# Performance work log

Measured on AMD Instinct MI355X. Metric: run time of the kernel, lower is better.

Reference implementation:

```python
"""Hybrid bidirectional encoder block (1 layer) with parallel gated token-mixer branches.

Inputs:  x (BATCH, SEQ, D_MODEL) float32 plus per-layer parameters stacked on a leading DEPTH axis.
Output:  (BATCH, SEQ, D_MODEL) = final RMSNorm of the residual stream.

Per layer:
  h = RMSNorm(x)
  one combined input projection of h -> columns partitioned into
     mixer A (grid GQA): q (8 heads), k, v (2 kv heads), SiLU gate path (1024)
     mixer B (dilated sliding-window attention): q, k, v for 3 head groups of 4 heads,
              SiLU gate path (512)
     two per-channel merge-gate logits (D_MODEL each, one per branch)
  A: per-head RMS-normalised q/k, 2-D axial rotary (row/col of a GRID_W-wide grid),
     bidirectional dense attention swept in 128-query blocks.
  B: partial rotary (theta 5e5, first quarter of head dims); each head group g uses a
     (window, dilation) pair and attends to keys at offsets 0, +-d, +-2d, ... +-window/2
     (keys gathered by stride); group outputs per head slot are combined with weights
     proportional to their softmax denominators.
  each branch output * SiLU(gate path) -> branch projection to D_MODEL
  merged = sigmoid(gA) * branchA + sigmoid(gB) * branchB -> output projection -> residual add
"""
import jax, jax.numpy as jnp
from jax import lax
import numpy as np

D_MODEL = 2048
BATCH = 4
SEQ = 2048
DEPTH = 1

HEAD_DIM = 128
GRID_W = 64
NORM_EPS = 1e-6
Q_BLOCK = 128

A_Q_HEADS = 8
A_KV_HEADS = 2
A_WIDTH = A_Q_HEADS * HEAD_DIM
A_KV_WIDTH = A_KV_HEADS * HEAD_DIM
AXIAL_THETA = 10000.0

B_PATTERNS = ((128, 1), (512, 4), (2048, 16))
B_GROUPS = len(B_PATTERNS)
B_HEADS_PER_GROUP = 4
B_WIDTH = B_HEADS_PER_GROUP * HEAD_DIM
PARTIAL_ROPE_DIM = HEAD_DIM // 4
ROPE_THETA = 500000.0

IN_SIZES = (A_WIDTH, A_KV_WIDTH, A_KV_WIDTH, A_WIDTH,
            B_GROUPS * B_WIDTH, B_GROUPS * B_WIDTH, B_GROUPS * B_WIDTH, B_WIDTH,
            D_MODEL, D_MODEL)
IN_COLS = sum(IN_SIZES)


def rms_norm(x, g):
    xf = x.astype(jnp.float32)
    y = xf * lax.rsqrt(jnp.mean(xf * xf, axis=-1, keepdims=True) + NORM_EPS)
    return (y * g.astype(jnp.float32)).astype(x.dtype)


def rope_angles(pos, dim, theta):
    expo = jnp.arange(0, dim, 2, dtype=jnp.float32) / dim
    inv_freq = 1.0 / jnp.power(jnp.asarray(theta, jnp.float32), expo)
    ang = pos.astype(jnp.float32)[:, None] * inv_freq[None, :]
    return jnp.cos(ang), jnp.sin(ang)


def apply_rotary(x, cos, sin):
    x1, x2 = jnp.split(x, 2, axis=-1)
    c = cos[None, :, None, :].astype(x.dtype)
    s = sin[None, :, None, :].astype(x.dtype)
    return jnp.concatenate([x1 * c - x2 * s, x1 * s + x2 * c], axis=-1)


def axial_rotary(x, row_id, col_id):
    half = HEAD_DIM // 2
    cr, sr = rope_angles(row_id, half, AXIAL_THETA)
    cc, sc = rope_angles(col_id, half, AXIAL_THETA)
    return jnp.concatenate([apply_rotary(x[..., :half], cr, sr),
                            apply_rotary(x[..., half:], cc, sc)], axis=-1)


def partial_rotary(x, pos):
    c, s = rope_angles(pos, PARTIAL_ROPE_DIM, ROPE_THETA)
    return jnp.concatenate([apply_rotary(x[..., :PARTIAL_ROPE_DIM], c, s),
                            x[..., PARTIAL_ROPE_DIM:]], axis=-1)


def grid_gqa_attention(q, k, v):
    B, S, Hq, D = q.shape
    G = Hq // A_KV_HEADS
    nb = S // Q_BLOCK
    scale = D ** -0.5
    qb = q.reshape(B, nb, Q_BLOCK, A_KV_HEADS, G, D).transpose(1, 0, 2, 3, 4, 5)

    def block(q_blk):
        s = jnp.einsum('bqhgd,bkhd->bhgqk', q_blk, k).astype(jnp.float32) * scale
        p = jax.nn.softmax(s, axis=-1).astype(v.dtype)
        return jnp.einsum('bhgqk,bkhd->bqhgd', p, v)

    o = lax.map(block, qb)
    return o.transpose(1, 0, 2, 3, 4, 5).reshape(B, S, Hq * D)


def dilated_band_attention(q, k, v, dilation, half):
    """Keys at offsets k*dilation, |k| <= half, around each query (self included).
    q/k/v (B,S,H,D) -> output (B,S,H,D), log-denominator (B,S,H) float32."""
    B, S, H, D = q.shape
    L = S // dilation
    C = half
    nblk = -(-L // C)
    Lp = nblk * C
    scale = D ** -0.5

    def by_stride(t):
        return t.reshape(B, L, dilation, H, D).transpose(0, 2, 1, 3, 4)

    qr, kr, vr = by_stride(q), by_stride(k), by_stride(v)
    qr = jnp.pad(qr, ((0, 0), (0, 0), (0, Lp - L), (0, 0), (0, 0)))
    kv_pad = ((0, 0), (0, 0), (C, Lp - L + C), (0, 0), (0, 0))
    kp = jnp.pad(kr, kv_pad).reshape(B, dilation, nblk + 2, C, H, D)
    vp = jnp.pad(vr, kv_pad).reshape(B, dilation, nblk + 2, C, H, D)

    def band(t):
        return jnp.concatenate([t[:, :, :-2], t[:, :, 1:-1], t[:, :, 2:]], axis=3)

    kband, vband = band(kp), band(vp)
    qb = qr.reshape(B, dilation, nblk, C, H, D)

    qi = jnp.arange(C)[:, None]
    kj = jnp.arange(3 * C)[None, :]
    rel = kj - C - qi
    kpos = jnp.arange(nblk)[:, None, None] * C + kj[None] - C
    valid = (jnp.abs(rel) <= half)[None] & (kpos >= 0) & (kpos < L)

    s = jnp.einsum('brnqhe,brnkhe->brnhqk', qb, kband).astype(jnp.float32) * scale
    s = jnp.where(valid[None, None, :, None], s, -1e30)
    m = jnp.max(s, axis=-1, keepdims=True)
    p = jnp.exp(s - m)
    l = jnp.sum(p, axis=-1)
    o = jnp.einsum('brnhqk,brnkhe->brnqhe', p.astype(v.dtype), vband)
    o = o / l.transpose(0, 1, 2, 4, 3)[..., None].astype(o.dtype)
    lse = (m[..., 0] + jnp.log(l)).transpose(0, 1, 2, 4, 3)

    o = o.reshape(B, dilation, Lp, H, D)[:, :, :L].transpose(0, 2, 1, 3, 4).reshape(B, S, H, D)
    lse = lse.reshape(B, dilation, Lp, H)[:, :, :L].transpose(0, 2, 1, 3).reshape(B, S, H)
    return o, lse


def setup_inputs(seed: int = 0) -> dict:
    key = jax.random.key(seed)
    ks = jax.random.split(key, 10)
    f32 = jnp.float32
    x = jax.random.normal(ks[0], (BATCH, SEQ, D_MODEL), f32)
    norm_gain = 1.0 + 0.02 * jax.random.normal(ks[1], (DEPTH, D_MODEL), f32)
    w_in = jax.random.normal(ks[2], (DEPTH, D_MODEL, IN_COLS), f32) * D_MODEL ** -0.5
    q_norm_gain = 1.0 + 0.02 * jax.random.normal(ks[3], (DEPTH, HEAD_DIM), f32)
    k_norm_gain = 1.0 + 0.02 * jax.random.normal(ks[4], (DEPTH, HEAD_DIM), f32)
    merge_gate_bias = 0.01 * jax.random.normal(ks[5], (DEPTH, 2, D_MODEL), f32)
    w_branch_a = jax.random.normal(ks[6], (DEPTH, A_WIDTH, D_MODEL), f32) * A_WIDTH ** -0.5
    w_branch_b = jax.random.normal(ks[7], (DEPTH, B_WIDTH, D_MODEL), f32) * B_WIDTH ** -0.5
    w_out = jax.random.normal(ks[8], (DEPTH, D_MODEL, D_MODEL), f32) * D_MODEL ** -0.5
    final_norm_gain = 1.0 + 0.02 * jax.random.normal(ks[9], (D_MODEL,), f32)
    return {"x": x, "norm_gain": norm_gain, "w_in": w_in, "q_norm_gain": q_norm_gain,
            "k_norm_gain": k_norm_gain, "merge_gate_bias": merge_gate_bias,
            "w_branch_a": w_branch_a, "w_branch_b": w_branch_b, "w_out": w_out,
            "final_norm_gain": final_norm_gain}


def reference(x, norm_gain, w_in, q_norm_gain, k_norm_gain, merge_gate_bias,
              w_branch_a, w_branch_b, w_out, final_norm_gain):
    B, S, _ = x.shape
    rows = S // GRID_W
    row_grid, col_grid = jnp.meshgrid(jnp.arange(rows, dtype=jnp.int32),
                                      jnp.arange(GRID_W, dtype=jnp.int32), indexing='ij')
    row_id, col_id = row_grid.reshape(-1), col_grid.reshape(-1)
    pos = jnp.arange(S, dtype=jnp.int32)
    split_at = [int(c) for c in np.cumsum(IN_SIZES)[:-1]]

    for l in range(DEPTH):
        h = rms_norm(x, norm_gain[l])
        proj = jnp.einsum('bsd,dc->bsc', h, w_in[l])
        qa, ka, va, ga, qb, kb, vb, gb, za, zb = jnp.split(proj, split_at, axis=-1)

        qa = axial_rotary(rms_norm(qa.reshape(B, S, A_Q_HEADS, HEAD_DIM), q_norm_gain[l]), row_id, col_id)
        ka = axial_rotary(rms_norm(ka.reshape(B, S, A_KV_HEADS, HEAD_DIM), k_norm_gain[l]), row_id, col_id)
        va = va.reshape(B, S, A_KV_HEADS, HEAD_DIM)
        ya = grid_gqa_attention(qa, ka, va) * jax.nn.silu(ga)
        pa = jnp.einsum('bsc,cd->bsd', ya, w_branch_a[l])

        nh = B_GROUPS * B_HEADS_PER_GROUP
        qb = partial_rotary(qb.reshape(B, S, nh, HEAD_DIM), pos).reshape(B, S, B_GROUPS, B_HEADS_PER_GROUP, HEAD_DIM)
        kb = partial_rotary(kb.reshape(B, S, nh, HEAD_DIM), pos).reshape(B, S, B_GROUPS, B_HEADS_PER_GROUP, HEAD_DIM)
        vb = vb.reshape(B, S, B_GROUPS, B_HEADS_PER_GROUP, HEAD_DIM)
        outs, lses = [], []
        for g, (window, dilation) in enumerate(B_PATTERNS):
            o_g, lse_g = dilated_band_attention(qb[:, :, g], kb[:, :, g], vb[:, :, g],
                                                dilation, window // (2 * dilation))
            outs.append(o_g)
            lses.append(lse_g)
        wts = jax.nn.softmax(jnp.stack(lses, axis=0), axis=0)
        ob = jnp.sum(wts[..., None].astype(x.dtype) * jnp.stack(outs, axis=0), axis=0)
        yb = ob.reshape(B, S, B_WIDTH) * jax.nn.silu(gb)
        pb = jnp.einsum('bsc,cd->bsd', yb, w_branch_b[l])

        merged = (jax.nn.sigmoid(za + merge_gate_bias[l, 0]) * pa
                  + jax.nn.sigmoid(zb + merge_gate_bias[l, 1]) * pb)
        x = x + jnp.einsum('bsd,de->bse', merged, w_out[l])

    return rms_norm(x, final_norm_gain)
```

## Files before the change

### kernel.hip

```cpp
#include <hip/hip_runtime.h>
#include <cstdio>
#include <cstdint>
#include <cmath>
__device__ __forceinline__ int fresh_lane() { int l; asm volatile("v_mbcnt_lo_u32_b32 %0, -1, 0\n\tv_mbcnt_hi_u32_b32 %0, -1, %0" : "=v"(l)); return l; }
namespace pg8 {
#define PG8_LAS __attribute__((address_space(3)))
typedef unsigned short bf16_t;
typedef short bf16x8 __attribute__((ext_vector_type(8)));
typedef float f32x4 __attribute__((ext_vector_type(4)));
typedef unsigned u32x4 __attribute__((ext_vector_type(4)));
typedef int v4i_t __attribute__((ext_vector_type(4)));
constexpr int BM = 256, BK = 64, HALF = 128, HTB = HALF * BK * 2  , STAGE_BYTES = 8 * HTB, NXCD = 8;

__host__ __device__ __forceinline__ int lds_byte(int r, int c) { const int st = (r >> 4) * 2 + (c >> 5), rr = r & 15, cc = c & 31, ob = rr * 64 + cc * 2; return st * 1024 + (ob ^ (((ob >> 9) & 1) << 5)); }
__host__ __device__ __forceinline__ void stage_rc(int b, int& R, int& C) { const int st = b / 1024, sb = b % 1024, swz = sb ^ (((sb >> 9) & 1) << 5); R = (st >> 1) * 16 + swz / 64; C = (st & 1) * 32 + (swz % 64) / 2; }
__host__ __device__ __forceinline__ int perm32(int rho) { const int n = rho >> 4, i = rho & 15; return 8 * (i >> 2) + 4 * n + (i & 3); }

struct Unit { int pm, pn; };
struct Gemm { const bf16_t* A; const bf16_t* Bt; int M, N, K; };

struct StaticOrder {
    int nM, nN, nwg, G, c, WGM;
    __host__ __device__ void init(int M, int N, int G_, int c_, int wgm = 4) { nM = M / BM; nN = N / BM; nwg = nM * nN; G = G_; c = c_; WGM = wgm; }
    __host__ __device__ bool next(int i, Unit& u) const { const long L = (long)i * G + c; if (L >= nwg) return false; unit_of((int)L, u); return true; }
// ... 56 lines not shown
                        const f32x4 lo = y0 * c - y1 * sn, hi = y0 * sn + y1 * c;
                        bf16_t* p = O + (size_t)row * ldc + pn * BM + bj * HALF + i0;
                        *(unsigned long long*)p = pk4(lo); *(unsigned long long*)(p + 16) = pk4(hi); } }
        } else if (pn >= 30) {
            const int which = pn >= 38 ? 1 : 0, pnz = pn - (which ? 38 : 30);
            const float* bs = bias + which * 2048 + pnz * BM + wc * 32 + 8 * fq;
            bf16_t* dst = (which ? SB : SA) + ((((size_t)(u.pm * 8 + pnz) * 8 + (wr * 4 + wc)) * 16) * 64 + (fq * 16 + fr)) * 8;
#pragma unroll
            for (int bj = 0; bj < 2; ++bj) { const f32x4 b0 = *(const f32x4*)(bs + bj * HALF), b1 = *(const f32x4*)(bs + bj * HALF + 4);
#pragma unroll
                for (int ai = 0; ai < 2; ++ai)
#pragma unroll
                    for (int m = 0; m < 4; ++m) { const f32x4 v0 = (acc[ai][bj][m][0] * sc) + b0, v1 = (acc[ai][bj][m][1] * sc) + b1; float sg[8];
#pragma unroll
                        for (int e = 0; e < 4; ++e) { sg[e] = __builtin_amdgcn_rcpf(1.f + __builtin_amdgcn_exp2f(v0[e] * -1.4426950408889634f)); sg[4 + e] = __builtin_amdgcn_rcpf(1.f + __builtin_amdgcn_exp2f(v1[e] * -1.4426950408889634f)); }
                        u32x4 w; w.x = cvt_pk_bf16(sg[0], sg[1]); w.y = cvt_pk_bf16(sg[2], sg[3]); w.z = cvt_pk_bf16(sg[4], sg[5]); w.w = cvt_pk_bf16(sg[6], sg[7]);
                        __builtin_nontemporal_store(w, (u32x4*)(dst + (ai * 8 + bj * 4 + m) * 512)); } }
        } else {
            const bool act = (pn >= 6 && pn < 10) || pn == 28 || pn == 29;
            const int col0 = pn * BM + wc * 32 + 8 * fq;
#pragma unroll
            for (int ai = 0; ai < 2; ++ai)
#pragma unroll
                for (int m = 0; m < 4; ++m) { bf16_t* rowp = O + (size_t)(row0 + ai * HALF + m * 16) * ldc + col0;
#pragma unroll
                    for (int bj = 0; bj < 2; ++bj) { f32x4 v0 = (acc[ai][bj][m][0] * sc), v1 = (acc[ai][bj][m][1] * sc);
                        if (act) {
#pragma unroll
                            for (int e = 0; e < 4; ++e) { v0[e] = v0[e] * __builtin_amdgcn_rcpf(1.f + __builtin_amdgcn_exp2f(v0[e] * -1.4426950408889634f)); v1[e] = v1[e] * __builtin_amdgcn_rcpf(1.f + __builtin_amdgcn_exp2f(v1[e] * -1.4426950408889634f)); } }
                        u32x4 w; w.x = cvt_pk_bf16(v0[0], v0[1]); w.y = cvt_pk_bf16(v0[2], v0[3]); w.z = cvt_pk_bf16(v1[0], v1[1]); w.w = cvt_pk_bf16(v1[2], v1[3]);
                        *(u32x4*)(rowp + bj * HALF) = w; } }
        }
    }
};
struct EpiMerge2 {
    static constexpr bool PERM = false, AFTER_DRAIN = false, FP8 = false; static constexpr int HOOK_T = 16; static constexpr bool INIT_ACC = false;
    const bf16_t* SA; const bf16_t* SB; bf16_t* O; int ldc;
    __device__ __forceinline__ void mid(f32x4 (&acc)[2][2][4][2], const Unit& u, int wr, int wc, int fr, int fq) const {
        int lane = fq * 16 + fr; asm volatile("" : "+v"(lane));
        const size_t base = ((((size_t)(u.pm * 8 + u.pn) * 8 + (wr * 4 + wc)) * 16) * 64 + lane) * 8;
#pragma unroll
        for (int f = 0; f < 16; ++f) { const int ai = f >> 3, bj = (f >> 2) & 1, m = f & 3;
            const u32x4 a = __builtin_nontemporal_load((const u32x4*)(SA + base + f * 512)), b = *(const u32x4*)(SB + base + f * 512);
            f32x4 r0, r1;
#pragma unroll
            for (int e = 0; e < 4; ++e) { const float q_lo = __uint_as_float(a[e] << 16) * __builtin_amdgcn_rcpf(__uint_as_float(b[e] << 16)), q_hi = __uint_as_float(a[e] & 0xffff0000u) * __builtin_amdgcn_rcpf(__uint_as_float(b[e] & 0xffff0000u));
                if (e < 2) { r0[2 * e] = q_lo; r0[2 * e + 1] = q_hi; } else { r1[2 * e - 4] = q_lo; r1[2 * e - 3] = q_hi; } }
            acc[ai][bj][m][0] *= r0; acc[ai][bj][m][1] *= r1; }
    }
    __device__ __forceinline__ void operator()(const f32x4 (&acc)[2][2][4][2], const Unit& u, int wr, int wc, int fr_, int fq_) const {
        (void)fr_; (void)fq_; const int ln_ = fresh_lane(), fr = ln_ & 15, fq = ln_ >> 4;
        const int lane = fq * 16 + fr, row0 = u.pm * BM + wr * 64 + fr, col0 = u.pn * BM + wc * 32 + 8 * fq;
        const size_t base = ((((size_t)(u.pm * 8 + u.pn) * 8 + (wr * 4 + wc)) * 16) * 64 + lane) * 8;
#pragma unroll
        for (int f = 0; f < 16; ++f) { const int ai = f >> 3, bj = (f >> 2) & 1, m = f & 3;
            const u32x4 b = __builtin_nontemporal_load((const u32x4*)(SB + base + f * 512));
            const f32x4 v0 = acc[ai][bj][m][0], v1 = acc[ai][bj][m][1];
            u32x4 w; w.x = cvt_pk_bf16(v0[0] * __uint_as_float(b[0] << 16), v0[1] * __uint_as_float(b[0] & 0xffff0000u)); w.y = cvt_pk_bf16(v0[2] * __uint_as_float(b[1] << 16), v0[3] * __uint_as_float(b[1] & 0xffff0000u));
            w.z = cvt_pk_bf16(v1[0] * __uint_as_float(b[2] << 16), v1[1] * __uint_as_float(b[2] & 0xffff0000u)); w.w = cvt_pk_bf16(v1[2] * __uint_as_float(b[3] << 16), v1[3] * __uint_as_float(b[3] & 0xffff0000u));
            *(u32x4*)(O + (size_t)(row0 + ai * HALF + m * 16) * ldc + col0 + bj * HALF) = w; }
    }
};
struct EpiResidNorm {
    static constexpr bool PERM = false, AFTER_DRAIN = true, FP8 = false, INIT_ACC = true; static constexpr int HOOK_T = -1;
    const float* base; float* out; int ldc; const float* gain; float* xb; unsigned* cnt; int ntn; float eps;
    __device__ __forceinline__ void init(f32x4 (&acc)[2][2][4][2], const Unit& u, int wr, int wc, int fr, int fq) const {
        const int row0 = u.pm * BM + wr * 64 + fr, col0 = u.pn * BM + wc * 32 + 4 * fq;
#pragma unroll
        for (int ai = 0; ai < 2; ++ai)
#pragma unroll
            for (int m = 0; m < 4; ++m) { const size_t off = (size_t)(row0 + ai * HALF + m * 16) * ldc + col0;
#pragma unroll
                for (int bj = 0; bj < 2; ++bj)
#pragma unroll
                    for (int n = 0; n < 2; ++n) acc[ai][bj][m][n] = __builtin_nontemporal_load((const f32x4*)(base + off + bj * HALF + n * 16)); }
    }
    __device__ __forceinline__ void fused(f32x4 (&acc)[2][2][4][2], const Unit& u, int wr, int wc, int fr_, int fq_, PG8_LAS unsigned char* lds, int wid, int lane) const {
        (void)fr_; (void)fq_; const int ln_ = fresh_lane(), fr = ln_ & 15, fq = ln_ >> 4;
        PG8_LAS float* Pp = (PG8_LAS float*)lds;
        PG8_LAS float* Sr = (PG8_LAS float*)(lds + 4096);
        const int row0 = u.pm * BM + wr * 64 + fr, col0 = u.pn * BM + wc * 32 + 4 * fq;
#pragma unroll
        for (int ai = 0; ai < 2; ++ai)
#pragma unroll
            for (int m = 0; m < 4; ++m) { float ss = 0.f;
#pragma unroll
                for (int bj = 0; bj < 2; ++bj)
#pragma unroll
                    for (int n = 0; n < 2; ++n) { const f32x4 o = acc[ai][bj][m][n];
                        ss += (o[0] * o[0] + o[1] * o[1]) + (o[2] * o[2] + o[3] * o[3]); }
                ss += __shfl_xor(ss, 16); ss += __shfl_xor(ss, 32);
                if (fq == 0) Pp[(ai * HALF + wr * 64 + m * 16 + fr) * 4 + wc] = ss; }
        asm volatile("s_waitcnt lgkmcnt(0)" ::: "memory"); __builtin_amdgcn_s_barrier(); asm volatile("" ::: "memory");
        const int tid = wid * 64 + lane;
        if (tid < 256) { const f32x4 p = *(const PG8_LAS f32x4*)(Pp + tid * 4);
            __hip_atomic_store(xb + (size_t)(u.pm * BM + tid) * 8 + u.pn, (p[0] + p[1]) + (p[2] + p[3]), __ATOMIC_RELAXED, __HIP_MEMORY_SCOPE_AGENT); }
        asm volatile("s_waitcnt vmcnt(0)" ::: "memory"); __builtin_amdgcn_s_barrier(); asm volatile("" ::: "memory");
        if (tid == 0) __hip_atomic_fetch_add(cnt + 64 * u.pm, 1u, __ATOMIC_RELAXED, __HIP_MEMORY_SCOPE_AGENT);
        if (wid == 0) { unsigned spins = 0;
            while ((unsigned)__builtin_amdgcn_readfirstlane(__hip_atomic_load(cnt + 64 * u.pm, __ATOMIC_RELAXED, __HIP_MEMORY_SCOPE_AGENT)) < (unsigned)ntn) { __builtin_amdgcn_s_sleep(2); if (++spins > (1u << 22)) break; }
            __builtin_amdgcn_fence(__ATOMIC_ACQUIRE, "agent"); }
        asm volatile("s_waitcnt vmcnt(0) lgkmcnt(0)" ::: "memory"); __builtin_amdgcn_s_barrier(); asm volatile("" ::: "memory");
        if (tid < 256) { const float* slot = xb + (size_t)(u.pm * BM + tid) * 8; float tot = 0.f;
#pragma unroll
            for (int t = 0; t < 8; ++t) tot += __hip_atomic_load(slot + t, __ATOMIC_RELAXED, __HIP_MEMORY_SCOPE_AGENT);
            Sr[tid] = rsqrtf(tot * (1.0f / 2048.0f) + eps); }
        asm volatile("s_waitcnt lgkmcnt(0)" ::: "memory"); __builtin_amdgcn_s_barrier(); asm volatile("" ::: "memory");
#pragma unroll
        for (int bj = 0; bj < 2; ++bj)
#pragma unroll
            for (int n = 0; n < 2; ++n) { const f32x4 g = *(const f32x4*)(gain + col0 + bj * HALF + n * 16);
#pragma unroll
                for (int ai = 0; ai < 2; ++ai)
// ... 231 lines not shown
  for (int d0 = 0; d0 < 8; ++d0) qr[d0] = SQ::tobf(SQ::ld8(Qw + d0 * 16));
  const int sr = tid >> 4, sc = (tid & 15) * 8, vst0 = v_st(sr, sc), vst1 = v_st(32 + sr, sc);
  const unsigned toff = (unsigned)(sr * LDK + sc);
  const int vb0 = (int)(uintptr_t)V_lds + v_rd_base(lane);
  struct { typename St::T vs0, vs1, ks0, ks1; } sr_[SDEPTH];
#define SLOAD(i, k0) do { const bf16* vb_ = Vh + (long)(k0) * LDK; const bf16* kb_ = Kh + (long)(k0) * LDK; \
    sr_[i].vs0 = St::ld8(vb_ + toff); sr_[i].vs1 = St::ld8(vb_ + 32 * LDK + toff); \
    sr_[i].ks0 = St::ld8(kb_ + toff); sr_[i].ks1 = St::ld8(kb_ + 32 * LDK + toff); } while (0)
#define SWRITE(b, i) do { *(bf16x8*)((char*)V_lds + (b) * SHM_V + vst0) = St::tobf(sr_[i].vs0);          \
    *(bf16x8*)((char*)V_lds + (b) * SHM_V + vst1) = St::tobf(sr_[i].vs1); int kc = sc * 2;               \
    *(bf16x8*)((char*)K_lds + (b) * SHM_K + KSWZ(sr, kc)) = St::tobf(sr_[i].ks0);                       \
    *(bf16x8*)((char*)K_lds + (b) * SHM_K + KSWZ(32 + sr, kc)) = St::tobf(sr_[i].ks1); } while (0)
#define SWAIT() do { if constexpr (SDEPTH == 2) asm volatile("s_waitcnt vmcnt(4)" ::: "memory"); else asm volatile("s_waitcnt vmcnt(0)" ::: "memory"); } while (0)
#define RESC(a) do { if (__any((a) < 1.f)) { if (hi == 0) al_l[r32] = (a); asm volatile("s_waitcnt lgkmcnt(0)" ::: "memory"); \
    for (int d = 0; d < 4; ++d) for (int r = 0; r < 16; ++r) o[d][r] *= al_l[crow(r, hi)]; } } while (0)
  f32x16 pA0, pA1, pB0, pB1; float mnA, mnB, alA, alB; bf16x8 pa0, pa1, pa2, pa3; const int NT = seq / KVBLK;
  constexpr int SE = 0, SO = SDEPTH - 1;
  SLOAD(SE, 0); asm volatile("s_waitcnt vmcnt(0)" ::: "memory"); SWRITE(0, SE); __syncthreads();
  qkt(pA0, pA1, K_lds, qr, r32, hi); partialSM(pA0, pA1, m_reg, mnA, alA);
  SLOAD(SO, KVBLK); if constexpr (SDEPTH == 2) { if (2 < NT) SLOAD(SE, 2 * KVBLK); }
  SWAIT(); SWRITE(1, SO); __syncthreads();
  for (int j = 1; j + 1 < NT; j += 2) {
    SBAR(); qkt(pB0, pB1, (bf16*)((char*)K_lds + SHM_K), qr, r32, hi);
    finishSM(pA0, pA1, alA, l_reg, pa0, pa1, pa2, pa3); SBAR();
    SLOAD(SO, (j + SDEPTH) * KVBLK); SBAR();
    pv_d0(o, vb0, pa0, pa1, pa2, pa3); partialSM(pB0, pB1, m_reg, mnB, alB);
    __syncthreads(); SWAIT(); SWRITE(0, SE);
    RESC(alB); __syncthreads();
    SBAR(); qkt(pA0, pA1, K_lds, qr, r32, hi);
    finishSM(pB0, pB1, alB, l_reg, pa0, pa1, pa2, pa3); SBAR();
    if (SDEPTH == 1 || j + 3 < NT) SLOAD(SE, (j + 1 + SDEPTH) * KVBLK); SBAR();
    pv_d0(o, vb0 + (int)SHM_V, pa0, pa1, pa2, pa3); partialSM(pA0, pA1, m_reg, mnA, alA);
    __syncthreads(); SWAIT(); SWRITE(1, SO);
    RESC(alA); __syncthreads();
  }
  SBAR(); qkt(pB0, pB1, (bf16*)((char*)K_lds + SHM_K), qr, r32, hi);
  finishSM(pA0, pA1, alA, l_reg, pa0, pa1, pa2, pa3); SBAR();
  pv_d0(o, vb0, pa0, pa1, pa2, pa3); partialSM(pB0, pB1, m_reg, mnB, alB);
  __syncthreads(); RESC(alB);
  finishSM(pB0, pB1, alB, l_reg, pa0, pa1, pa2, pa3); SBAR();
  pv_d0(o, vb0 + (int)SHM_V, pa0, pa1, pa2, pa3);
  if (hi == 0) li_l[r32] = l_reg; asm volatile("s_waitcnt lgkmcnt(0)" ::: "memory");
  float rli[16];
#pragma unroll
  for (int r = 0; r < 16; ++r) rli[r] = __builtin_amdgcn_rcpf(li_l[crow(r, hi)]);
  __syncthreads();
  { float* stg = (float*)(lds + wid * 16384);
#pragma unroll
    for (int r = 0; r < 16; ++r) { const int orow = crow(r, hi);
#pragma unroll
      for (int d0 = 0; d0 < 4; ++d0) stg[orow * 128 + d0 * 32 + r32] = o[d0][r] * rli[r]; }
    asm volatile("s_waitcnt lgkmcnt(0)" ::: "memory");
    const int ch = lane & 15, rb = lane >> 4;
    const bf16* Gw = Gb + (long)(wid * QBLK + rb) * LDQ + ch * 8; bf16* Yw = Yb + (long)(wid * QBLK + rb) * LDY + ch * 8;
    u32x4 gq[8];
#pragma unroll
    for (int i = 0; i < 8; ++i) gq[i] = *(const u32x4*)(Gw + (long)(4 * i) * LDQ);
#pragma unroll
    for (int i = 0; i < 8; ++i) { const float* sp = stg + (4 * i + rb) * 128 + ch * 8;
      const f32x4_ a = *(const f32x4_*)sp, b = *(const f32x4_*)(sp + 4); u32x4 w;
      w[0] = cvtpk(a[0] * __uint_as_float(gq[i][0] << 16), a[1] * __uint_as_float(gq[i][0] & 0xffff0000u));
      w[1] = cvtpk(a[2] * __uint_as_float(gq[i][1] << 16), a[3] * __uint_as_float(gq[i][1] & 0xffff0000u));
      w[2] = cvtpk(b[0] * __uint_as_float(gq[i][2] << 16), b[1] * __uint_as_float(gq[i][2] & 0xffff0000u));
      w[3] = cvtpk(b[2] * __uint_as_float(gq[i][3] << 16), b[3] * __uint_as_float(gq[i][3] & 0xffff0000u));
      *(u32x4*)(Yw + (long)(4 * i) * LDY) = w; } }
  __syncthreads();
#undef SLOAD
#undef SWRITE
#undef SWAIT
#undef RESC
}

__device__ __forceinline__ void attn_band_unit(const bf16* __restrict__ P, bf16* __restrict__ OG, float* __restrict__ LSE, int g, int b, int h, int blk, int cqb, int ckb, int cvb, int seqlen, int ntok, char* lds, const int wave_) {
  using St = Stage<bf16>;
  const int wid = wave_, lane = fresh_lane(), tid = wid * 64 + lane, r32 = lane & 31, hi = lane >> 5;
  bf16* V_lds = (bf16*)lds; bf16* K_lds = (bf16*)(lds + 2 * SHM_V);
  float* ws = (float*)(lds + 2 * SHM_V + 2 * SHM_K) + wid * 64; float* li_l = ws; float* al_l = ws + 32;
  const int dil = (g == 0) ? 1 : (g == 1 ? 4 : 16), head = g * 4 + h;
  int rq, lq0, ntile, t_lo, res0;
  if (g < 2) { const int kb = (g == 0) ? blk : (blk & 1), nt_all = seqlen / dil / 64; res0 = (g == 0) ? 0 : (blk >> 1);
    rq = res0; lq0 = 256 * kb + 32 * wid; t_lo = (4 * kb - 1 < 0) ? 0 : 4 * kb - 1; const int t_hi = (4 * kb + 5 > nt_all) ? nt_all : 4 * kb + 5; ntile = t_hi - t_lo; }
  else { res0 = 2 * blk; rq = res0 + (wid >> 2); lq0 = 32 * (wid & 3); t_lo = 0; ntile = 4; }
  const long tok0 = (long)b * seqlen;
  const bf16* Pq = P + cqb + head * D; const bf16* Pk = P + ckb + head * D; const bf16* Pv = P + cvb + head * D;
  float m_reg = -1e30f, l_reg = 0; f32x16 o[4] = {}; bf16x8 qr[8];
  { const bf16* Qw = Pq + (tok0 + (long)(lq0 + r32) * dil + rq) * LDQ + hi * 8;
#pragma unroll
    for (int d0 = 0; d0 < 8; ++d0) qr[d0] = St::ld8(Qw + d0 * 16); }
  const int sr = tid >> 4, sc = (tid & 15) * 8, vst0 = v_st(sr, sc), vst1 = v_st(32 + sr, sc);
  const int vb0 = (int)(uintptr_t)V_lds + v_rd_base(lane);
  typename St::T vs0, vs1, ks0, ks1, vt0, vt1, kt0, kt1;
#define TILE_RK(tt) ((g < 2) ? res0 : res0 + ((tt) >> 1))
#define TILE_LK0(tt) ((g < 2) ? 64 * (t_lo + (tt)) : 64 * ((tt) & 1))
#define BLOAD(tt, V0, V1, K0, K1) do { const int rk_ = TILE_RK(tt), lk_ = TILE_LK0(tt); const long ta = (tok0 + (long)(lk_ + sr) * dil + rk_) * LDK + sc, tb = (tok0 + (long)(lk_ + 32 + sr) * dil + rk_) * LDK + sc; \
    V0 = St::ld8(Pv + ta); V1 = St::ld8(Pv + tb); K0 = St::ld8(Pk + ta); K1 = St::ld8(Pk + tb); } while (0)
#define BWRITE(V0, V1, K0, K1) do { *(bf16x8*)((char*)V_lds + vst0) = V0; *(bf16x8*)((char*)V_lds + vst1) = V1; const int kc = sc * 2; \
    *(bf16x8*)((char*)K_lds + KSWZ(sr, kc)) = K0; *(bf16x8*)((char*)K_lds + KSWZ(32 + sr, kc)) = K1; } while (0)
#define BCOMPUTE(tt) do { const int rk = TILE_RK(tt), lk0 = TILE_LK0(tt); \
    const bool need = (rk == rq) && (lk0 + 63 >= lq0 - 64) && (lk0 <= lq0 + 95); \
    if (need) { \
      f32x16 p0, p1; float mn, alpha; bf16x8 pa0, pa1, pa2, pa3; \
      qkt(p0, p1, K_lds, qr, r32, hi); \
      const int dd = lk0 - lq0 - r32 + 4 * hi;                      \
      _Pragma("unroll") for (int r = 0; r < 16; ++r) { const int d0_ = dd + (r & 3) + 8 * (r >> 2), d1_ = d0_ + 32; \
        if (d0_ < -64 || d0_ > 64) p0[r] = -INFINITY; if (d1_ < -64 || d1_ > 64) p1[r] = -INFINITY; } \
      partialSM(p0, p1, m_reg, mn, alpha); \
      if (__any(alpha < 1.f)) { if (hi == 0) al_l[r32] = alpha; asm volatile("s_waitcnt lgkmcnt(0)" ::: "memory"); \
        _Pragma("unroll") for (int d = 0; d < 4; ++d) _Pragma("unroll") for (int r = 0; r < 16; ++r) o[d][r] *= al_l[crow(r, hi)]; } \
      finishSM(p0, p1, alpha, l_reg, pa0, pa1, pa2, pa3); SBAR(); \
      pv_d0(o, vb0, pa0, pa1, pa2, pa3); \
    } } while (0)
  BLOAD(0, vs0, vs1, ks0, ks1); if (ntile > 1) BLOAD(1, vt0, vt1, kt0, kt1);
  for (int tt = 0; tt < ntile; tt += 2) {
    __syncthreads();
    BWRITE(vs0, vs1, ks0, ks1);
    __syncthreads();
    if (tt + 2 < ntile) BLOAD(tt + 2, vs0, vs1, ks0, ks1);
    BCOMPUTE(tt);
// ... 174 lines not shown
    for (;;) {
        sum = 0u; cnt = 0u; mine = 0u;
#pragma unroll
        for (unsigned j = 0; j < 16; ++j) { const unsigned c = xb_ld(&bar[XB_XCNT(j)]); sum += c; cnt += (c > 0u) ? 1u : 0u; mine = (j == x) ? c : mine; }
        if (sum == G) break;
        __builtin_amdgcn_s_sleep(1);
        if ((++sp & 255u) == 0u) { if (xb_ld(&bar[XB_TMO])) break; if (sp > XB_SPIN_CAP) { atomicAdd(&bar[XB_TMO], 1u); break; } }
    }
    nloc = mine > 0u ? mine : 1u; nx = cnt > 0u ? cnt : 1u;
}

__device__ __forceinline__ void xcd_barrier(const XcdBarrier& b, const int wave_) {
    asm volatile("s_waitcnt vmcnt(0)" ::: "memory");
    __syncthreads();
    if (wave_ == 0 && fresh_lane() == 0) {
        unsigned* bar = b.bar;
        __builtin_amdgcn_s_waitcnt(0);
        unsigned nloc = b.st[0], nx = b.st[1];
        if (nloc == 0u) { xcd_barrier_complete(bar, b.x, nloc, nx); b.st[0] = nloc; b.st[1] = nx; }
        const unsigned old = xb_add(&bar[XB_XSUB(b.x)], 1u);
        const unsigned gen = old / nloc;
        if (old + 1u == (gen + 1u) * nloc) {
            __builtin_amdgcn_fence(__ATOMIC_RELEASE, "agent");
            asm volatile("s_waitcnt vmcnt(0)" ::: "memory");
            const unsigned og = xb_add(&bar[XB_TOP], 1u);
            const unsigned tg = og / nx;
            if (og + 1u == (tg + 1u) * nx) xb_add(&bar[XB_TOPGEN], 1u);
            else XB_SPIN(xb_ld(&bar[XB_TOPGEN]) == tg, bar);
            __builtin_amdgcn_fence(__ATOMIC_ACQUIRE, "agent");
            xb_add(&bar[XB_XGEN(b.x)], 1u);
            asm volatile("s_waitcnt vmcnt(0)" ::: "memory");
        } else {
            XB_SPIN(xb_ld(&bar[XB_XGEN(b.x)]) == gen, bar);
            __builtin_amdgcn_fence(__ATOMIC_ACQUIRE, "agent");
            asm volatile("s_waitcnt vmcnt(0)" ::: "memory");
        }
    }
    __syncthreads();
}

struct Args { const float* in[10]; float* out; unsigned char* ws; int ph_lo, ph_hi; };

__global__ void __launch_bounds__(NWAVES * 64, 2) mk_fwd(Args args) {
    extern __shared__ __attribute__((aligned(16))) unsigned char lds[];
    const int wave = __builtin_amdgcn_readfirstlane((int)threadIdx.x >> 6);
#define TID_LANE const int lane = fresh_lane(); const int tid = wave * 64 + lane; (void)tid; (void)lane;
    const int G = gridDim.x, bx = blockIdx.x;
    const int vcu = (G % 8 == 0) ? (bx % 8) * (G / 8) + bx / 8 : bx;
    unsigned char* ws = args.ws;
    const float* x = args.in[0]; const float* ng = args.in[1]; const float* w_in = args.in[2];
    bf16_t* WT_IN = (bf16_t*)(ws + WS_WTIN); bf16_t* HB = (bf16_t*)(ws + WS_HB); bf16_t* P = (bf16_t*)(ws + WS_P);
    float* COSA = (float*)(ws + WS_TAB); float* SINA = COSA + 2048; float* COSP = COSA + 4096; float* SINP = COSP + 32768;
    bf16_t* OG = (bf16_t*)(ws + WS_OG); float* LSE = (float*)(ws + WS_LSE); unsigned* CTL = (unsigned*)(ws + WS_CTL) + 4096;
    bf16_t* WT_AB = (bf16_t*)(ws + WS_WTAB); bf16_t* WT_O = (bf16_t*)(ws + WS_WTO); bf16_t* Y = (bf16_t*)(ws + WS_Y); bf16_t* MG = HB; unsigned char* H8 = ws + WS_H8; unsigned char* WTZ8 = ws + WS_WTZ8; bf16_t* SA = (bf16_t*)(ws + WS_SA); bf16_t* SB = (bf16_t*)(ws + WS_SB); float* XB = (float*)(ws + WS_XB); unsigned* PCNT = (unsigned*)(ws + WS_CTL) + 8192;
    const int lo = args.ph_lo, hi = args.ph_hi;
    volatile LAS unsigned* MISC = (volatile LAS unsigned*)((LAS unsigned char*)lds + 131072 + 320);
    if (threadIdx.x < 32) MISC[threadIdx.x] = 0u;
    __syncthreads();
    XcdBarrier bar = xcd_barrier_post((unsigned*)(ws + WS_CTL), MISC + 8);
#define GRID_BAR() xcd_barrier(bar, wave)
#define IN(k) (lo <= (k) && (k) < hi)
#define BOTH(k) (IN(k) && IN((k) + 1))
    if (IN(0)) { TID_LANE
        LAS float* scr = (LAS float*)((LAS unsigned char*)lds + wave * 16384);
        const int gw = vcu * NWAVES + wave, NGW = G * NWAVES;
        constexpr int I_IN = (DM / 64) * (NC / 32);
        { const TrSrc t{w_in, NC, WT_IN, DM, 0, -1, WTZ8, 7680}; tr_matrix(t, I_IN, gw, NGW, lane, scr); }
        for (int i = bx * (NWAVES * 64) + tid; i < 2048 + 32768; i += G * NWAVES * 64) {
            if (i < 2048) { const int pos = i >> 5, fi = i & 31; const float a = (float)pos * (1.0f / powf(10000.0f, (float)fi / 32.0f)); COSA[i] = cosf(a); SINA[i] = sinf(a); }
            else { const int k = i - 2048, pos = k >> 4, fi = k & 15; const float a = (float)pos * (1.0f / powf(500000.0f, (float)fi / 16.0f)); COSP[k] = cosf(a); SINP[k] = sinf(a); }
        }
        rms_rows(x, ng, HB, H8, gw, NGW, NTOK, lane);
        if (BOTH(0)) GRID_BAR();
    }
    if (IN(1)) { TID_LANE
        const float dsc = 1.0f / (H8_SCALE * W8_SCALE);
        {
            pg8::Gemm g{HB, WT_IN + (size_t)14 * 256 * DM, NTOK, 16 * 256, DM}; pg8::StaticOrder S; S.init(NTOK, 16 * 256, G, bx, 8);
            pg8::EpiIn<false> E{P, PITCH, COSA, SINA, COSP, SINP, args.in[3], args.in[4], args.in[5], SA, SB, (LAS float*)((LAS unsigned char*)lds + 131072 + 1024), EPS, 1.0f};
            pg8::gemm_phase<pg8::EpiIn<false>, pg8::StaticOrder, true, true>((LAS unsigned char*)lds, g, S, E, wave);
        }
        {
            pg8::Gemm g8{(const bf16_t*)H8, (const bf16_t*)WTZ8, NTOK, 30 * 256, DM / 2}; pg8::StaticOrder S8; S8.init(NTOK, 30 * 256, G, bx, 4);
            pg8::EpiIn<true> E8{P, PITCH, COSA, SINA, COSP, SINP, args.in[3], args.in[4], args.in[5], SA, SB, (LAS float*)((LAS unsigned char*)lds + 131072 + 1024), EPS, dsc};
            pg8::gemm_phase<pg8::EpiIn<true>, pg8::StaticOrder, true, true>((LAS unsigned char*)lds, g8, S8, E8, wave);
        }
        const int nheavy = ((NTOK / 256) * 30) % G;
        {
            const int first = nheavy > 0 ? nheavy : 0, nidle = G - first;
            if (bx >= first) {
                LAS float* scr = (LAS float*)((LAS unsigned char*)lds + wave * 16384);
                const int gw2 = (bx - first) * NWAVES + wave, NGW2 = nidle * NWAVES;
                constexpr int I_A = (1024 / 64) * (DM / 32), I_B = (512 / 64) * (DM / 32), I_O = (DM / 64) * (DM / 32);
                { const TrSrc t{args.in[6], DM, WT_AB, 1536, 0, 1, nullptr, 0}; tr_matrix(t, I_A, gw2, NGW2, lane, scr); }
                { const TrSrc t{args.in[7], DM, WT_AB, 1536, 1024, 1, nullptr, 0}; tr_matrix(t, I_B, gw2, NGW2, lane, scr); }
                { const TrSrc t{args.in[8], DM, WT_O, DM, 0, 0, nullptr, 0}; tr_matrix(t, I_O, gw2, NGW2, lane, scr); }
            }
        }
        if (BOTH(1)) GRID_BAR();
    }
    if (IN(2)) { TID_LANE
        for (int u = bx; u < 384; u += G) {
            const int blk = u & 7, h = (u >> 3) & 3, b = (u >> 5) & 3, g = u >> 7;
            att::attn_band_unit(P, OG, LSE, g, b, h, blk, C_QB, C_KB, C_VB, SEQ, NTOK, (char*)lds, wave);
        }
        asm volatile("s_waitcnt vmcnt(0)" ::: "memory"); __syncthreads();
        if (tid == 0) { __builtin_amdgcn_fence(__ATOMIC_RELEASE, "agent"); asm volatile("s_waitcnt vmcnt(0)" ::: "memory"); __hip_atomic_fetch_add(CTL, 1u, __ATOMIC_RELAXED, __HIP_MEMORY_SCOPE_AGENT); }
        for (int u = bx; u < 256; u += G) {
            const int pair = u & 7, inner = u >> 3, b = pair >> 1, hkv = pair & 1, hq = hkv * 4 + (inner >> 3), qb = inner & 7;
            const size_t row0 = (size_t)b * SEQ + qb * 256;
            att::attn_dense_body(P + row0 * PITCH + C_QA + hq * 128, P + (size_t)b * SEQ * PITCH + C_KA + hkv * 128, P + (size_t)b * SEQ * PITCH + C_VA + hkv * 128,
                                 P + row0 * PITCH + C_GA + hq * 128, Y + row0 * 1536 + hq * 128, SEQ, (char*)lds, wave);
        }
        const int mfirst = (384 - G > 0 && 384 - G < G) ? 384 - G : 0, nmerge = G - mfirst;
        if (bx >= mfirst) {
            if (tid == 0) { unsigned spins = 0; while (__hip_atomic_load(CTL, __ATOMIC_RELAXED, __HIP_MEMORY_SCOPE_AGENT) < (unsigned)G) { __builtin_amdgcn_s_sleep(4); if (++spins > (1u << 24)) break; }
                __builtin_amdgcn_fence(__ATOMIC_ACQUIRE, "agent"); asm volatile("s_waitcnt vmcnt(0)" ::: "memory"); }
            __syncthreads();
            for (int c0 = (bx - mfirst) * (NWAVES * 64) + tid; c0 < NTOK * 64; c0 += 2 * nmerge * NWAVES * 64) {
                v4u a0[2], a1[2], a2[2], gz[2]; float e0[2], e1[2], e2[2]; int tok[2], c8[2]; bool ok[2];
#pragma unroll
                for (int q = 0; q < 2; ++q) { const int ci = c0 + q * nmerge * NWAVES * 64; ok[q] = ci < NTOK * 64; const int cj = ok[q] ? ci : c0; tok[q] = cj >> 6; c8[q] = (cj & 63) * 8; const int h = c8[q] >> 7;
                    e0[q] = LSE[((size_t)0 * NTOK + tok[q]) * 4 + h]; e1[q] = LSE[((size_t)1 * NTOK + tok[q]) * 4 + h]; e2[q] = LSE[((size_t)2 * NTOK + tok[q]) * 4 + h];
                    a0[q] = *(const v4u*)(OG + ((size_t)0 * NTOK + tok[q]) * 512 + c8[q]); a1[q] = *(const v4u*)(OG + ((size_t)1 * NTOK + tok[q]) * 512 + c8[q]); a2[q] = *(const v4u*)(OG + ((size_t)2 * NTOK + tok[q]) * 512 + c8[q]);
                    gz[q] = *(const v4u*)(P + (size_t)tok[q] * PITCH + C_GB + c8[q]); }
#pragma unroll
                for (int q = 0; q < 2; ++q) { const float mx = fmaxf(e0[q], fmaxf(e1[q], e2[q])); float w0 = __expf(e0[q] - mx), w1 = __expf(e1[q] - mx), w2 = __expf(e2[q] - mx); const float inv = 1.f / (w0 + w1 + w2); w0 *= inv; w1 *= inv; w2 *= inv;
                    v4u w;
#pragma unroll
                    for (int e = 0; e < 4; ++e) {
                        const float lo = w0 * __uint_as_float(a0[q][e] << 16) + w1 * __uint_as_float(a1[q][e] << 16) + w2 * __uint_as_float(a2[q][e] << 16);
                        const float hh = w0 * __uint_as_float(a0[q][e] & 0xffff0000u) + w1 * __uint_as_float(a1[q][e] & 0xffff0000u) + w2 * __uint_as_float(a2[q][e] & 0xffff0000u);
                        w[e] = pk2(lo * __uint_as_float(gz[q][e] << 16), hh * __uint_as_float(gz[q][e] & 0xffff0000u)); }
                    if (ok[q]) *(v4u*)(Y + (size_t)tok[q] * 1536 + 1024 + c8[q]) = w; }
            }
        }
        if (BOTH(2)) GRID_BAR();
    }
    if (IN(3)) {
        pg8::Gemm g{Y, WT_AB, NTOK, DM, 1536}; pg8::StaticOrder S; S.init(NTOK, DM, G, bx, 4);
        pg8::EpiMerge2 E{SA, SB, MG, DM};
        pg8::gemm_phase<pg8::EpiMerge2, pg8::StaticOrder, true, true>((LAS unsigned char*)lds, g, S, E, wave);
        if (BOTH(3)) GRID_BAR();
    }
    if (IN(4)) {
        pg8::Gemm g{MG, WT_O, NTOK, DM, DM}; pg8::StaticOrder S; S.init(NTOK, DM, G, bx, 4);
        pg8::EpiResidNorm E{x, args.out, DM, args.in[9], XB, PCNT, 8, EPS};
        if (G == 256) pg8::gemm_phase<pg8::EpiResidNorm, pg8::StaticOrder, false, true>((LAS unsigned char*)lds, g, S, E, wave);
    }
#undef IN
#undef BOTH
}


extern "C" void kernel_launch(void* const* d_in, const int* in_sizes, int n_in, void* d_out, int out_size, void* d_ws, size_t ws_size, hipStream_t stream) {
    static int grid = 0;
    if (grid == 0) {
        if (n_in != 10 || in_sizes[0] != NTOK * DM || out_size != NTOK * DM || ws_size < WS_END) { fprintf(stderr, "kernel_launch: unexpected shapes / workspace (%zu)\n", ws_size); grid = -1; return; }
        int dev = 0, cus = 0, per_cu = 0;
        if (hipGetDevice(&dev) != hipSuccess || hipDeviceGetAttribute(&cus, hipDeviceAttributeMultiprocessorCount, dev) != hipSuccess) { grid = -1; return; }
        if (hipFuncSetAttribute((const void*)mk_fwd, hipFuncAttributeMaxDynamicSharedMemorySize, LDS_BYTES) != hipSuccess) { fprintf(stderr, "kernel_launch: hipFuncSetAttribute failed\n"); grid = -1; return; }
        if (hipOccupancyMaxActiveBlocksPerMultiprocessor(&per_cu, (const void*)mk_fwd, NWAVES * 64, LDS_BYTES) != hipSuccess || per_cu < 1) { fprintf(stderr, "kernel_launch: occupancy query says %d\n", per_cu); grid = -1; return; }
        grid = cus;
    }
    if (grid < 0) return;
    if (hipMemsetAsync((char*)d_ws + WS_CTL, 0, 131072, stream) != hipSuccess) { fprintf(stderr, "kernel_launch: memset failed\n"); return; }
    Args a{};
    for (int i = 0; i < 10; ++i) a.in[i] = (const float*)d_in[i];
    a.out = (float*)d_out; a.ws = (unsigned char*)d_ws; a.ph_lo = 0; a.ph_hi = 5;
    void* kargs[] = {&a};
    hipError_t e = hipLaunchCooperativeKernel((const void*)mk_fwd, dim3(grid), dim3(NWAVES * 64), kargs, LDS_BYTES, stream);
    if (e != hipSuccess) fprintf(stderr, "kernel_launch: cooperative launch failed: %s (grid %d)\n", hipGetErrorString(e), grid);
}
```

Measured before the change: 528.2 us.

## Replace grid barriers with per-row-block counters between attention, merge and projection phases

When the grid is 256 blocks, the full grid barriers after the branch-merge phase and after the branch projection GEMM are replaced by per-M-row-block atomic counters. Each downstream GEMM tile waits only for the attention and merge work covering its own rows, and the merge work is remapped so each block handles a contiguous token range. Several global stores are also switched to raw buffer stores. This removes global synchronization stalls, in exchange for spin-wait fragility and reliance on counter reset and exact work-count assumptions.

```diff
diff --git a/kernel.hip b/kernel.hip
--- a/kernel.hip
+++ b/kernel.hip
@@ -132,13 +132,15 @@
         (void)fr_; (void)fq_; const int ln_ = fresh_lane(), fr = ln_ & 15, fq = ln_ >> 4;
         const int lane = fq * 16 + fr, row0 = u.pm * BM + wr * 64 + fr, col0 = u.pn * BM + wc * 32 + 8 * fq;
         const size_t base = ((((size_t)(u.pm * 8 + u.pn) * 8 + (wr * 4 + wc)) * 16) * 64 + lane) * 8;
+        bf16_t* Oq = O; asm volatile("" : "+s"(Oq));
+        const __amdgpu_buffer_rsrc_t rsO = __builtin_amdgcn_make_buffer_rsrc((void*)Oq, 0, 8192 * 2048 * 2, 0x00020000);
 #pragma unroll
         for (int f = 0; f < 16; ++f) { const int ai = f >> 3, bj = (f >> 2) & 1, m = f & 3;
             const u32x4 b = __builtin_nontemporal_load((const u32x4*)(SB + base + f * 512));
             const f32x4 v0 = acc[ai][bj][m][0], v1 = acc[ai][bj][m][1];
             u32x4 w; w.x = cvt_pk_bf16(v0[0] * __uint_as_float(b[0] << 16), v0[1] * __uint_as_float(b[0] & 0xffff0000u)); w.y = cvt_pk_bf16(v0[2] * __uint_as_float(b[1] << 16), v0[3] * __uint_as_float(b[1] & 0xffff0000u));
             w.z = cvt_pk_bf16(v1[0] * __uint_as_float(b[2] << 16), v1[1] * __uint_as_float(b[2] & 0xffff0000u)); w.w = cvt_pk_bf16(v1[2] * __uint_as_float(b[3] << 16), v1[3] * __uint_as_float(b[3] & 0xffff0000u));
-            *(u32x4*)(O + (size_t)(row0 + ai * HALF + m * 16) * ldc + col0 + bj * HALF) = w; }
+            __builtin_amdgcn_raw_buffer_store_b128(w, rsO, (int)(((size_t)(row0 + ai * HALF + m * 16) * ldc + col0 + bj * HALF) * 2), 0, 16); }
     }
 };
 struct EpiResidNorm {
@@ -476,7 +478,9 @@
       for (int d0 = 0; d0 < 4; ++d0) stg[orow * 128 + d0 * 32 + r32] = o[d0][r] * rli[r]; }
     asm volatile("s_waitcnt lgkmcnt(0)" ::: "memory");
     const int ch = lane & 15, rb = lane >> 4;
-    const bf16* Gw = Gb + (long)(wid * QBLK + rb) * LDQ + ch * 8; bf16* Yw = Yb + (long)(wid * QBLK + rb) * LDY + ch * 8;
+    const bf16* Gw = Gb + (long)(wid * QBLK + rb) * LDQ + ch * 8; const int yoff = ((wid * QBLK + rb) * LDY + ch * 8) * 2;
+    bf16* Yq = Yb; asm volatile("" : "+s"(Yq));
+    const __amdgpu_buffer_rsrc_t rsY = __builtin_amdgcn_make_buffer_rsrc((void*)Yq, 0, 0x40000000, 0x00020000);
     u32x4 gq[8];
 #pragma unroll
     for (int i = 0; i < 8; ++i) gq[i] = *(const u32x4*)(Gw + (long)(4 * i) * LDQ);
@@ -487,7 +491,7 @@
       w[1] = cvtpk(a[2] * __uint_as_float(gq[i][1] << 16), a[3] * __uint_as_float(gq[i][1] & 0xffff0000u));
       w[2] = cvtpk(b[0] * __uint_as_float(gq[i][2] << 16), b[1] * __uint_as_float(gq[i][2] & 0xffff0000u));
       w[3] = cvtpk(b[2] * __uint_as_float(gq[i][3] << 16), b[3] * __uint_as_float(gq[i][3] & 0xffff0000u));
-      *(u32x4*)(Yw + (long)(4 * i) * LDY) = w; } }
+      __builtin_amdgcn_raw_buffer_store_b128(w, rsY, yoff + (4 * i) * LDY * 2, 0, 16); } }
   __syncthreads();
 #undef SLOAD
 #undef SWRITE
@@ -768,7 +772,7 @@
     bf16_t* WT_IN = (bf16_t*)(ws + WS_WTIN); bf16_t* HB = (bf16_t*)(ws + WS_HB); bf16_t* P = (bf16_t*)(ws + WS_P);
     float* COSA = (float*)(ws + WS_TAB); float* SINA = COSA + 2048; float* COSP = COSA + 4096; float* SINP = COSP + 32768;
     bf16_t* OG = (bf16_t*)(ws + WS_OG); float* LSE = (float*)(ws + WS_LSE); unsigned* CTL = (unsigned*)(ws + WS_CTL) + 4096;
-    bf16_t* WT_AB = (bf16_t*)(ws + WS_WTAB); bf16_t* WT_O = (bf16_t*)(ws + WS_WTO); bf16_t* Y = (bf16_t*)(ws + WS_Y); bf16_t* MG = HB; unsigned char* H8 = ws + WS_H8; unsigned char* WTZ8 = ws + WS_WTZ8; bf16_t* SA = (bf16_t*)(ws + WS_SA); bf16_t* SB = (bf16_t*)(ws + WS_SB); float* XB = (float*)(ws + WS_XB); unsigned* PCNT = (unsigned*)(ws + WS_CTL) + 8192;
+    bf16_t* WT_AB = (bf16_t*)(ws + WS_WTAB); bf16_t* WT_O = (bf16_t*)(ws + WS_WTO); bf16_t* Y = (bf16_t*)(ws + WS_Y); bf16_t* MG = HB; unsigned char* H8 = ws + WS_H8; unsigned char* WTZ8 = ws + WS_WTZ8; bf16_t* SA = (bf16_t*)(ws + WS_SA); bf16_t* SB = (bf16_t*)(ws + WS_SB); float* XB = (float*)(ws + WS_XB); unsigned* PCNT = (unsigned*)(ws + WS_CTL) + 8192; unsigned* PC2 = (unsigned*)(ws + WS_CTL) + 10240;
     const int lo = args.ph_lo, hi = args.ph_hi;
     volatile LAS unsigned* MISC = (volatile LAS unsigned*)((LAS unsigned char*)lds + 131072 + 320);
     if (threadIdx.x < 32) MISC[threadIdx.x] = 0u;
@@ -827,16 +831,20 @@
             const size_t row0 = (size_t)b * SEQ + qb * 256;
             att::attn_dense_body(P + row0 * PITCH + C_QA + hq * 128, P + (size_t)b * SEQ * PITCH + C_KA + hkv * 128, P + (size_t)b * SEQ * PITCH + C_VA + hkv * 128,
                                  P + row0 * PITCH + C_GA + hq * 128, Y + row0 * 1536 + hq * 128, SEQ, (char*)lds, wave);
+            if (G == 256) { asm volatile("s_waitcnt vmcnt(0)" ::: "memory"); __syncthreads();
+                if (tid == 0) __hip_atomic_fetch_add(PC2 + 64 * (b * 8 + qb), 1u, __ATOMIC_RELAXED, __HIP_MEMORY_SCOPE_AGENT); }
         }
         const int mfirst = (384 - G > 0 && 384 - G < G) ? 384 - G : 0, nmerge = G - mfirst;
         if (bx >= mfirst) {
             if (tid == 0) { unsigned spins = 0; while (__hip_atomic_load(CTL, __ATOMIC_RELAXED, __HIP_MEMORY_SCOPE_AGENT) < (unsigned)G) { __builtin_amdgcn_s_sleep(4); if (++spins > (1u << 24)) break; }
                 __builtin_amdgcn_fence(__ATOMIC_ACQUIRE, "agent"); asm volatile("s_waitcnt vmcnt(0)" ::: "memory"); }
             __syncthreads();
-            for (int c0 = (bx - mfirst) * (NWAVES * 64) + tid; c0 < NTOK * 64; c0 += 2 * nmerge * NWAVES * 64) {
+            const int mj = bx - mfirst, mbase = (G == 256) ? (256 * (mj >> 2) + 64 * (mj & 3)) * 64 : mj * (NWAVES * 64), mend = (G == 256) ? mbase + 64 * 64 : NTOK * 64, mstep = (G == 256) ? NWAVES * 64 : nmerge * NWAVES * 64;
+            const __amdgpu_buffer_rsrc_t rsYm = __builtin_amdgcn_make_buffer_rsrc((void*)Y, 0, NTOK * 1536 * 2, 0x00020000);
+            for (int c0 = mbase + tid; c0 < mend; c0 += 2 * mstep) {
                 v4u a0[2], a1[2], a2[2], gz[2]; float e0[2], e1[2], e2[2]; int tok[2], c8[2]; bool ok[2];
 #pragma unroll
-                for (int q = 0; q < 2; ++q) { const int ci = c0 + q * nmerge * NWAVES * 64; ok[q] = ci < NTOK * 64; const int cj = ok[q] ? ci : c0; tok[q] = cj >> 6; c8[q] = (cj & 63) * 8; const int h = c8[q] >> 7;
+                for (int q = 0; q < 2; ++q) { const int ci = c0 + q * mstep; ok[q] = ci < mend; const int cj = ok[q] ? ci : c0; tok[q] = cj >> 6; c8[q] = (cj & 63) * 8; const int h = c8[q] >> 7;
                     e0[q] = LSE[((size_t)0 * NTOK + tok[q]) * 4 + h]; e1[q] = LSE[((size_t)1 * NTOK + tok[q]) * 4 + h]; e2[q] = LSE[((size_t)2 * NTOK + tok[q]) * 4 + h];
                     a0[q] = *(const v4u*)(OG + ((size_t)0 * NTOK + tok[q]) * 512 + c8[q]); a1[q] = *(const v4u*)(OG + ((size_t)1 * NTOK + tok[q]) * 512 + c8[q]); a2[q] = *(const v4u*)(OG + ((size_t)2 * NTOK + tok[q]) * 512 + c8[q]);
                     gz[q] = *(const v4u*)(P + (size_t)tok[q] * PITCH + C_GB + c8[q]); }
@@ -848,16 +856,34 @@
                         const float lo = w0 * __uint_as_float(a0[q][e] << 16) + w1 * __uint_as_float(a1[q][e] << 16) + w2 * __uint_as_float(a2[q][e] << 16);
                         const float hh = w0 * __uint_as_float(a0[q][e] & 0xffff0000u) + w1 * __uint_as_float(a1[q][e] & 0xffff0000u) + w2 * __uint_as_float(a2[q][e] & 0xffff0000u);
                         w[e] = pk2(lo * __uint_as_float(gz[q][e] << 16), hh * __uint_as_float(gz[q][e] & 0xffff0000u)); }
-                    if (ok[q]) *(v4u*)(Y + (size_t)tok[q] * 1536 + 1024 + c8[q]) = w; }
+                    if (ok[q]) __builtin_amdgcn_raw_buffer_store_b128(w, rsYm, (int)(((size_t)tok[q] * 1536 + 1024 + c8[q]) * 2), 0, 16); }
             }
-        }
-        if (BOTH(2)) GRID_BAR();
+            if (G == 256) { asm volatile("s_waitcnt vmcnt(0)" ::: "memory"); __syncthreads(); if (tid == 0) __hip_atomic_fetch_add(PC2 + 64 * (mj >> 2), 1u, __ATOMIC_RELAXED, __HIP_MEMORY_SCOPE_AGENT); }
+        }
+        if (BOTH(2) && G != 256) GRID_BAR();
     }
     if (IN(3)) {
         pg8::Gemm g{Y, WT_AB, NTOK, DM, 1536}; pg8::StaticOrder S; S.init(NTOK, DM, G, bx, 4);
+        if (G == 256 && IN(2)) {
+            pg8::Unit u2; if (S.next(0, u2)) {
+                unsigned* pc2 = PC2 + 64 * u2.pm;
+                if (wave == 0 && fresh_lane() == 0) { unsigned spins = 0; while (__hip_atomic_load(pc2, __ATOMIC_RELAXED, __HIP_MEMORY_SCOPE_AGENT) < 12u) { __builtin_amdgcn_s_sleep(2); if (++spins > (1u << 22)) break; }
+                    __builtin_amdgcn_fence(__ATOMIC_ACQUIRE, "agent"); asm volatile("s_waitcnt vmcnt(0)" ::: "memory"); }
+                __syncthreads(); } }
         pg8::EpiMerge2 E{SA, SB, MG, DM};
         pg8::gemm_phase<pg8::EpiMerge2, pg8::StaticOrder, true, true>((LAS unsigned char*)lds, g, S, E, wave);
-        if (BOTH(3)) GRID_BAR();
+        if (BOTH(3)) {
+            pg8::Unit u3; const bool has = S.next(0, u3);
+            if (G == 256 && has) {
+                unsigned* pc3 = (unsigned*)(ws + WS_CTL) + 5120 + 64 * u3.pm;
+                asm volatile("s_waitcnt vmcnt(0)" ::: "memory"); __syncthreads();
+                if (wave == 0 && fresh_lane() == 0) {
+                    __hip_atomic_fetch_add(pc3, 1u, __ATOMIC_RELAXED, __HIP_MEMORY_SCOPE_AGENT);
+                    unsigned spins = 0; while (__hip_atomic_load(pc3, __ATOMIC_RELAXED, __HIP_MEMORY_SCOPE_AGENT) < 8u) { __builtin_amdgcn_s_sleep(2); if (++spins > (1u << 22)) break; }
+                    __builtin_amdgcn_fence(__ATOMIC_ACQUIRE, "agent"); asm volatile("s_waitcnt vmcnt(0)" ::: "memory"); }
+                __syncthreads();
+            } else GRID_BAR();
+        }
     }
     if (IN(4)) {
         pg8::Gemm g{MG, WT_O, NTOK, DM, DM}; pg8::StaticOrder S; S.init(NTOK, DM, G, bx, 4);
```

Result: no change. 520.1 us (-1.5%).
